# Kernel tuning notes

Hardware: AMD Instinct MI355X
Metric: run time of the kernel (lower is better)

## Reference

```python
"""Hybrid streaming-encoder residual block (Hymba-style parallel head groups).

One layer (DEPTH = 1) of a macaron trunk:
  x <- x + 1/2 * SwiGLU_1(RMSNorm(x))
  h  = RMSNorm(x)
  [x_m | z_m | x_r | y_r] = h @ W_in              (one combined input projection)
  y_m = mLSTM head group (4 heads, chunkwise-parallel matrix memory)
  y_r = RG-LRU channel group (4 block-diagonal groups, causal conv + scan)
  x <- x + concat[RMSNorm(y_m), RMSNorm(y_r)] @ W_out (one output projection)
  x <- x + 1/2 * SwiGLU_2(RMSNorm(x))
  out = RMSNorm_final(x)
Inputs: x (BATCH, SEQ, D_MODEL) float32 plus per-layer parameters stacked on a
leading DEPTH axis. Output: (BATCH, SEQ, D_MODEL).
All mixers are causal in time (per frame), hence also chunk-causal for CHUNK = 64.
"""
import jax, jax.numpy as jnp
from jax import lax

D_MODEL = 1024
BATCH = 4
SEQ = 8192
DEPTH = 1

CHUNK = 64
D_MIX = 2 * D_MODEL
D_MLSTM = D_MIX // 2
D_RGLRU = D_MIX - D_MLSTM
MLSTM_HEADS = 4
MLSTM_HEAD_DIM = D_MLSTM // MLSTM_HEADS
QKV_BLOCK = 4
RGLRU_BLOCKS = 4
RGLRU_BLOCK_W = D_RGLRU // RGLRU_BLOCKS
CONV_W = 4
RGLRU_C = 8.0
D_FF = 2816
EPS = 1e-6
M_INIT = -1e30


def rmsnorm(x, g):
    xf = x.astype(jnp.float32)
    y = xf * lax.rsqrt(jnp.mean(xf * xf, axis=-1, keepdims=True) + EPS) * g.astype(jnp.float32)
    return y.astype(x.dtype)


def swiglu(x, wg, wu, wd):
    return (jax.nn.silu(x @ wg) * (x @ wu)) @ wd


def causal_dwconv(x, w, b):
    s = x.shape[1]
    xp = jnp.pad(x, ((0, 0), (CONV_W - 1, 0), (0, 0)))
    y = b
    for tap in range(CONV_W):
        y = y + w[tap] * xp[:, tap:tap + s]
    return y


def blockdiag(x, w):
    bsz, s, _ = x.shape
    nb, bi, bo = w.shape
    y = jnp.einsum('bsni,nio->bsno', x.reshape(bsz, s, nb, bi), w)
    return y.reshape(bsz, s, nb * bo)


def _mlstm_chunk_step(carry, inp):
    c_mem, n_mem, m_prev = carry
    q, k, v, ig, lf = inp
    L = q.shape[2]
    b = jnp.cumsum(lf, axis=-1)
    g = b[..., -1]
    causal = jnp.tril(jnp.ones((L, L), dtype=bool))
    dlog = b[..., :, None] - b[..., None, :] + ig[..., None, :]
    dlog = jnp.where(causal, dlog, -jnp.inf)
    inter = b + m_prev[..., None]
    m_row = jnp.maximum(inter, jnp.max(dlog, axis=-1))
    s = jnp.einsum('bhid,bhjd->bhij', q, k) * jnp.exp(dlog - m_row[..., None])
    inter_w = jnp.exp(inter - m_row)
    num = (jnp.einsum('bhij,bhjd->bhid', s, v)
           + inter_w[..., None] * jnp.einsum('bhvk,bhik->bhiv', c_mem, q))
    den = jnp.sum(s, axis=-1) + inter_w * jnp.einsum('bhk,bhik->bhi', n_mem, q)
    h = num / jnp.maximum(jnp.abs(den), jnp.exp(-m_row))[..., None]
    w = g[..., None] - b + ig
    m_new = jnp.maximum(g + m_prev, jnp.max(w, axis=-1))
    decay = jnp.exp(g + m_prev - m_new)
    wk = jnp.exp(w - m_new[..., None])
    c_new = decay[..., None, None] * c_mem + jnp.einsum('bhjv,bhjk->bhvk', v * wk[..., None], k)
    n_new = decay[..., None] * n_mem + jnp.einsum('bhj,bhjk->bhk', wk, k)
    return (c_new, n_new, m_new), h


def mlstm_group(x_m, z_m, conv_w, conv_b, wq, wk, wv, w_gates, b_gates, ln_w, skip):
    bsz, s, _ = x_m.shape
    H, dh = MLSTM_HEADS, MLSTM_HEAD_DIM
    nc = s // CHUNK
    xc = jax.nn.silu(causal_dwconv(x_m, conv_w, conv_b))
    q = blockdiag(xc, wq)
    k = blockdiag(xc, wk)
    v = blockdiag(x_m, wv)
    gates = (jnp.concatenate([q, k, v], axis=-1) @ w_gates + b_gates).astype(jnp.float32)
    ig = gates[..., :H]
    lf = jax.nn.log_sigmoid(gates[..., H:])

    def to_chunks(t):
        return t.astype(jnp.float32).reshape(bsz, nc, CHUNK, H, dh).transpose(1, 0, 3, 2, 4)

    def gate_chunks(t):
        return t.reshape(bsz, nc, CHUNK, H).transpose(1, 0, 3, 2)

    xs = (to_chunks(q), to_chunks(k) * (dh ** -0.5), to_chunks(v), gate_chunks(ig), gate_chunks(lf))
    carry0 = (jnp.zeros((bsz, H, dh, dh), jnp.float32),
              jnp.zeros((bsz, H, dh), jnp.float32),
              jnp.full((bsz, H), M_INIT, jnp.float32))
    _, hs = lax.scan(_mlstm_chunk_step, carry0, xs)
    h = hs.transpose(1, 0, 3, 2, 4).reshape(bsz, s, H, dh)
    mu = jnp.mean(h, axis=-1, keepdims=True)
    var = jnp.mean(jnp.square(h - mu), axis=-1, keepdims=True)
    hn = (h - mu) * lax.rsqrt(var + EPS) * ln_w.astype(jnp.float32).reshape(H, dh)
    hn = hn.reshape(bsz, s, D_MLSTM).astype(x_m.dtype)
    return (hn + skip * xc) * jax.nn.silu(z_m)


def _lin_combine(left, right):
    a_l, b_l = left
    a_r, b_r = right
    return a_l * a_r, a_r * b_l + b_r


def rglru_group(x_r, y_r, conv_w, conv_b, w_a, b_a, w_x, b_x, lam):
    xc = causal_dwconv(x_r, conv_w, conv_b)
    r = jax.nn.sigmoid((blockdiag(xc, w_a) + b_a).astype(jnp.float32))
    i = jax.nn.sigmoid((blockdiag(xc, w_x) + b_x).astype(jnp.float32))
    log_a = RGLRU_C * r * jax.nn.log_sigmoid(lam.astype(jnp.float32))
    a = jnp.exp(log_a)
    u = jnp.sqrt(-jnp.expm1(2.0 * log_a)) * (i * xc.astype(jnp.float32))
    _, h = lax.associative_scan(_lin_combine, (a, u), axis=1)
    return h.astype(x_r.dtype) * jax.nn.gelu(y_r)


def setup_inputs(seed: int = 0) -> dict:
    key = jax.random.key(seed)
    ks = iter(jax.random.split(key, 48))
    Ly = DEPTH
    H = MLSTM_HEADS

    def nrm(shape, scale):
        return jax.random.normal(next(ks), shape, jnp.float32) * scale

    def gain(shape):
        return 1.0 + nrm(shape, 0.02)

    x = nrm((BATCH, SEQ, D_MODEL), 1.0)
    norm_ffn1 = gain((Ly, D_MODEL))
    ffn1_wg = nrm((Ly, D_MODEL, D_FF), D_MODEL ** -0.5)
    ffn1_wu = nrm((Ly, D_MODEL, D_FF), D_MODEL ** -0.5)
    ffn1_wd = nrm((Ly, D_FF, D_MODEL), D_FF ** -0.5)
    norm_mix = gain((Ly, D_MODEL))
    w_in = nrm((Ly, D_MODEL, 2 * D_MLSTM + 2 * D_RGLRU), D_MODEL ** -0.5)
    m_conv_w = nrm((Ly, CONV_W, D_MLSTM), CONV_W ** -0.5)
    m_conv_b = nrm((Ly, D_MLSTM), 0.02)
    nqb = D_MLSTM // QKV_BLOCK
    m_wq = nrm((Ly, nqb, QKV_BLOCK, QKV_BLOCK), QKV_BLOCK ** -0.5)
    m_wk = nrm((Ly, nqb, QKV_BLOCK, QKV_BLOCK), QKV_BLOCK ** -0.5)
    m_wv = nrm((Ly, nqb, QKV_BLOCK, QKV_BLOCK), QKV_BLOCK ** -0.5)
    m_w_gates = nrm((Ly, 3 * D_MLSTM, 2 * H), (3 * D_MLSTM) ** -0.5)
    i_bias = nrm((Ly, H), 0.1)
    f_bias = jnp.linspace(3.0, 6.0, H, dtype=jnp.float32) + nrm((Ly, H), 0.1)
    m_b_gates = jnp.concatenate([i_bias, f_bias], axis=-1)
    m_ln_w = gain((Ly, D_MLSTM))
    m_skip = gain((Ly, D_MLSTM))
    r_conv_w = nrm((Ly, CONV_W, D_RGLRU), CONV_W ** -0.5)
    r_conv_b = nrm((Ly, D_RGLRU), 0.02)
    r_w_a = nrm((Ly, RGLRU_BLOCKS, RGLRU_BLOCK_W, RGLRU_BLOCK_W), RGLRU_BLOCK_W ** -0.5)
    r_b_a = nrm((Ly, D_RGLRU), 0.02)
    r_w_x = nrm((Ly, RGLRU_BLOCKS, RGLRU_BLOCK_W, RGLRU_BLOCK_W), RGLRU_BLOCK_W ** -0.5)
    r_b_x = nrm((Ly, D_RGLRU), 0.02)
    a0 = jax.random.uniform(next(ks), (Ly, D_RGLRU), jnp.float32, minval=0.9, maxval=0.999)
    sa = a0 ** (1.0 / RGLRU_C)
    r_lam = jnp.log(sa) - jnp.log1p(-sa)
    out_norm_m = gain((Ly, D_MLSTM))
    out_norm_r = gain((Ly, D_RGLRU))
    w_out = nrm((Ly, D_MIX, D_MODEL), D_MIX ** -0.5)
    norm_ffn2 = gain((Ly, D_MODEL))
    ffn2_wg = nrm((Ly, D_MODEL, D_FF), D_MODEL ** -0.5)
    ffn2_wu = nrm((Ly, D_MODEL, D_FF), D_MODEL ** -0.5)
    ffn2_wd = nrm((Ly, D_FF, D_MODEL), D_FF ** -0.5)
    norm_final = gain((D_MODEL,))
    return {"x": x, "norm_ffn1": norm_ffn1, "ffn1_wg": ffn1_wg, "ffn1_wu": ffn1_wu,
            "ffn1_wd": ffn1_wd, "norm_mix": norm_mix, "w_in": w_in,
            "m_conv_w": m_conv_w, "m_conv_b": m_conv_b, "m_wq": m_wq, "m_wk": m_wk,
            "m_wv": m_wv, "m_w_gates": m_w_gates, "m_b_gates": m_b_gates,
            "m_ln_w": m_ln_w, "m_skip": m_skip, "r_conv_w": r_conv_w,
            "r_conv_b": r_conv_b, "r_w_a": r_w_a, "r_b_a": r_b_a, "r_w_x": r_w_x,
            "r_b_x": r_b_x, "r_lam": r_lam, "out_norm_m": out_norm_m,
            "out_norm_r": out_norm_r, "w_out": w_out, "norm_ffn2": norm_ffn2,
            "ffn2_wg": ffn2_wg, "ffn2_wu": ffn2_wu, "ffn2_wd": ffn2_wd,
            "norm_final": norm_final}


def reference(x, norm_ffn1, ffn1_wg, ffn1_wu, ffn1_wd, norm_mix, w_in, m_conv_w, m_conv_b,
              m_wq, m_wk, m_wv, m_w_gates, m_b_gates, m_ln_w, m_skip, r_conv_w, r_conv_b,
              r_w_a, r_b_a, r_w_x, r_b_x, r_lam, out_norm_m, out_norm_r, w_out, norm_ffn2,
              ffn2_wg, ffn2_wu, ffn2_wd, norm_final):
    split_at = [D_MLSTM, 2 * D_MLSTM, 2 * D_MLSTM + D_RGLRU]
    for l in range(DEPTH):
        x = x + 0.5 * swiglu(rmsnorm(x, norm_ffn1[l]), ffn1_wg[l], ffn1_wu[l], ffn1_wd[l])
        h = rmsnorm(x, norm_mix[l])
        proj = h @ w_in[l]
        x_m, z_m, x_r, y_r = jnp.split(proj, split_at, axis=-1)
        out_m = mlstm_group(x_m, z_m, m_conv_w[l], m_conv_b[l], m_wq[l], m_wk[l], m_wv[l],
                            m_w_gates[l], m_b_gates[l], m_ln_w[l], m_skip[l]).astype(x.dtype)
        out_r = rglru_group(x_r, y_r, r_conv_w[l], r_conv_b[l], r_w_a[l], r_b_a[l],
                            r_w_x[l], r_b_x[l], r_lam[l]).astype(x.dtype)
        mixed = jnp.concatenate([rmsnorm(out_m, out_norm_m[l]),
                                 rmsnorm(out_r, out_norm_r[l])], axis=-1)
        x = x + mixed @ w_out[l]
        x = x + 0.5 * swiglu(rmsnorm(x, norm_ffn2[l]), ffn2_wg[l], ffn2_wu[l], ffn2_wd[l])
    return rmsnorm(x, norm_final)
```

## Files before the change

kernel.hip:

```cpp
#include <hip/hip_runtime.h>
#include <hip/hip_cooperative_groups.h>
#include <cstdio>
#include <cstdint>
namespace cg = cooperative_groups;

#define LAS __attribute__((address_space(3)))
typedef unsigned short bf16_t;
typedef short bf16x8 __attribute__((ext_vector_type(8)));
typedef float f32x4 __attribute__((ext_vector_type(4)));
typedef unsigned u32x4 __attribute__((ext_vector_type(4)));
typedef unsigned u32x2 __attribute__((ext_vector_type(2)));

constexpr int T = 32768, D = 1024, FF = 2816, SEQ = 8192, NB = 4;
constexpr float EPS = 1e-6f;
constexpr size_t MiB = 1u << 20;
constexpr size_t WS_SSA = 0, WS_SSB = 2 * MiB, WS_SSC = 4 * MiB, WS_SSD = 6 * MiB;
constexpr size_t WS_GATES = 8 * MiB;
constexpr size_t WS_AGG = 9 * MiB;
constexpr size_t WS_BAR = 14 * MiB;
constexpr size_t WS_C8 = 12 * MiB;
constexpr size_t WS_WG8 = 11 * MiB;
constexpr size_t WS_WGU1 = 16 * MiB;
constexpr size_t WS_WD1 = WS_WGU1 + 11 * MiB;
constexpr size_t WS_WIN = WS_WD1 + 11 * MiB / 2;
// ... 327 lines not shown
            const int g = e / 256, k0 = (e % 256) * 8;
            float o[8];
#pragma unroll
            for (int j = 0; j < 8; ++j) {
                float v = 0.f;
                if (g < 8) { const int k = k0 + j, c = k & 1023, n = c >> 2, i = c & 3;
                    if (k < 1024) { for (int oo = 0; oo < 4; ++oo) v += wq[n * 16 + i * 4 + oo] * Wg[(size_t)(4 * n + oo) * 8 + g] + wk[n * 16 + i * 4 + oo] * Wg[(size_t)(1024 + 4 * n + oo) * 8 + g]; }
                    else { for (int oo = 0; oo < 4; ++oo) v += wv[n * 16 + i * 4 + oo] * Wg[(size_t)(2048 + 4 * n + oo) * 8 + g]; } }
                o[j] = v;
            }
            *(u32x4*)(WG8 + (size_t)g * 2048 + k0) = pack8(o);
        }
    }
    if (blockIdx.x == 0) { float* C8 = (float*)(ws + WS_C8); const float* lam = a.in[I_LAM]; for (int e = tid; e < 1024; e += 512) C8[e] = 8.0f * logsig_acc_(lam[e]); }
    {
        const float* x = a.in[I_X]; bf16_t* XB = (bf16_t*)(ws + WS_XB); float* SS = (float*)(ws + WS_SSA);
        for (int m = gw; m < T; m += NGW) {
            const f32x4* xr = (const f32x4*)(x + (size_t)m * D) + lane;
            f32x4 v[4]; float s = 0.f;
#pragma unroll
            for (int j = 0; j < 4; ++j) { v[j] = xr[64 * j]; s += (v[j][0] * v[j][0] + v[j][1] * v[j][1]) + (v[j][2] * v[j][2] + v[j][3] * v[j][3]); }
            s = wave_sum(s);
            u32x2* o8 = (u32x2*)(XB + (size_t)m * D) + lane;
#pragma unroll
            for (int j = 0; j < 4; ++j) { u32x2 w; w.x = pk2(v[j][0], v[j][1]); w.y = pk2(v[j][2], v[j][3]); o8[64 * j] = w; }
            if (lane < 16) SS[(size_t)m * 16 + lane] = (lane == 0) ? s : 0.f;
        }
    }
}

template <bool SILU> __device__ __forceinline__ void conv_part(const bf16_t* in, bf16_t* out, const float* cw, const float* cb, int t0, int c0) {
    float w[4][8], b[8];
#pragma unroll
    for (int tap = 0; tap < 4; ++tap) { const f32x4 p = *(const f32x4*)(cw + tap * D + c0), q = *(const f32x4*)(cw + tap * D + c0 + 4); for (int j = 0; j < 4; ++j) { w[tap][j] = p[j]; w[tap][4 + j] = q[j]; } }
    { const f32x4 p = *(const f32x4*)(cb + c0), q = *(const f32x4*)(cb + c0 + 4); for (int j = 0; j < 4; ++j) { b[j] = p[j]; b[4 + j] = q[j]; } }
    float h0[8], h1[8], h2[8];
    const bool first = (t0 % SEQ) == 0;
    if (first) { for (int j = 0; j < 8; ++j) { h0[j] = 0.f; h1[j] = 0.f; h2[j] = 0.f; } }
    else {
        unpack8(*(const u32x4*)(in + (size_t)(t0 - 3) * D + c0), h0); unpack8(*(const u32x4*)(in + (size_t)(t0 - 2) * D + c0), h1); unpack8(*(const u32x4*)(in + (size_t)(t0 - 1) * D + c0), h2);
    }
    u32x4 cur[8];
#pragma unroll
    for (int i = 0; i < 8; ++i) cur[i] = *(const u32x4*)(in + (size_t)(t0 + i) * D + c0);
#pragma unroll
    for (int i = 0; i < 8; ++i) {
        float x[8], y[8]; unpack8(cur[i], x);
#pragma unroll
        for (int j = 0; j < 8; ++j) { float v = b[j] + w[0][j] * h0[j] + w[1][j] * h1[j] + w[2][j] * h2[j] + w[3][j] * x[j]; y[j] = SILU ? siluf_(v) : v; h0[j] = h1[j]; h1[j] = h2[j]; h2[j] = x[j]; }
        *(u32x4*)(out + (size_t)(t0 + i) * D + c0) = pack8(y);
    }
}
__device__ __forceinline__ void p4_conv(const Args& a) {
    unsigned char* ws = a.ws; const int tid = opaque_tid(), cgp = tid & 127, ts = tid >> 7;
    for (int u = blockIdx.x; u < T / 32; u += gridDim.x) {
        const int t0 = u * 32 + ts * 8, c0 = cgp * 8;
        conv_part<true>((const bf16_t*)(ws + WS_XM), (bf16_t*)(ws + WS_XC), a.in[I_MCW], a.in[I_MCB], t0, c0);
        conv_part<false>((const bf16_t*)(ws + WS_XR), (bf16_t*)(ws + WS_XB), a.in[I_RCW], a.in[I_RCB], t0, c0);
    }
}

__device__ __forceinline__ void p6_rg_agg(const Args& a) {
    unsigned char* ws = a.ws; const int tid = opaque_tid();
    const unsigned* LOGA = (const unsigned*)(ws + WS_XR); const unsigned* U = (const unsigned*)(ws + WS_U); float* AGG = (float*)(ws + WS_AGG);
    for (int tile = blockIdx.x; tile < 256; tile += gridDim.x) {
        const size_t row0 = (size_t)tile * 128;
        float sl0 = 0.f, sl1 = 0.f, h0 = 0.f, h1 = 0.f;
        for (int i0 = 0; i0 < 128; i0 += 16) {
            unsigned la[16], uu[16];
#pragma unroll
            for (int i = 0; i < 16; ++i) { la[i] = LOGA[(row0 + i0 + i) * 512 + tid]; uu[i] = U[(row0 + i0 + i) * 512 + tid]; }
#pragma unroll
            for (int i = 0; i < 16; ++i) { const float l0 = bflo(la[i]), l1 = bfhi(la[i]); sl0 += l0; sl1 += l1; h0 = __expf(l0) * h0 + bflo(uu[i]); h1 = __expf(l1) * h1 + bfhi(uu[i]); }
        }
        f32x4 o = {sl0, h0, sl1, h1};
        *(f32x4*)(AGG + ((size_t)tile * 1024 + 2 * tid) * 2) = o;
    }
}

template <int CTRL, int RMASK> __device__ __forceinline__ float dppf(float old, float src) {
    return __builtin_bit_cast(float, __builtin_amdgcn_update_dpp(__builtin_bit_cast(int, old), __builtin_bit_cast(int, src), CTRL, RMASK, 0xf, false));
}
__device__ __forceinline__ float readlane_f(float v, int l) { return __builtin_bit_cast(float, __builtin_amdgcn_readlane(__builtin_bit_cast(int, v), l)); }
namespace ml {
constexpr int QP = 264, SP = 72;
constexpr int O_QS = 0, O_KS = 33792, O_SS = 67584, O_VT = 76800, O_VW = 81408, O_CS = 86016, O_OSM = 102912, O_TAB = 111360, O_WTS = 113920, O_END = 126208;
}
__device__ __forceinline__ void p6_mlstm(const Args& a, unsigned char* lds) {
    using namespace ml;
    unsigned char* ws = a.ws;
    const int tid = opaque_tid(), lane = tid & 63, w = __builtin_amdgcn_readfirstlane(tid >> 6), fr = lane & 15, fq = lane >> 4;
    bf16_t* Qs = (bf16_t*)(lds + O_QS); bf16_t* Ks = (bf16_t*)(lds + O_KS); bf16_t* Ss = (bf16_t*)(lds + O_SS);
    bf16_t* Vt = (bf16_t*)(lds + O_VT); bf16_t* Vw = (bf16_t*)(lds + O_VW); bf16_t* Cs = (bf16_t*)(lds + O_CS);
    float* Osm = (float*)(lds + O_OSM); float* TAB = (float*)(lds + O_TAB); float* WTS = (float*)(lds + O_WTS);
    const bf16_t* XC = (const bf16_t*)(ws + WS_XC); const bf16_t* XM = (const bf16_t*)(ws + WS_XM); const float* GATES = (const float*)(ws + WS_GATES);
    bf16_t* HM = (bf16_t*)(ws + WS_XB);
    for (int unit = blockIdx.x; unit < 256; unit += gridDim.x) {
        const int xcd = unit & 7, idx = unit >> 3, bh = xcd * 2 + (idx >> 4), vs = idx & 15, b = bh >> 2, h = bh & 3;
        __syncthreads();
        for (int e = tid; e < 64 * SP / 2; e += 512) ((unsigned*)Ss)[e] = 0u;
        for (int e = tid; e < 32 * SP / 2; e += 512) { const int row = e / (SP / 2); ((unsigned*)Vt)[e] = (row == 16) ? 0x3F803F80u : 0u; ((unsigned*)Vw)[e] = 0u; }
        for (int e = tid; e < 32 * QP / 2; e += 512) ((unsigned*)Cs)[e] = 0u;
        for (int e = tid; e < 1024; e += 512) { const int g = e >> 4, bb = (e >> 2) & 3, aa = e & 3; const float* wq = a.in[I_WQ] + (h * 64 + g) * 16; const float* wk = a.in[I_WK] + (h * 64 + g) * 16;
            float v = 0.f; for (int o = 0; o < 4; ++o) v += wq[bb * 4 + o] * wk[aa * 4 + o]; WTS[e] = v * 0.0625f; }
        for (int e = tid; e < 1024; e += 512) WTS[2048 + e] = a.in[I_WV][h * 1024 + e];
        f32x4 Cacc[2][2];
#pragma unroll
        for (int i = 0; i < 2; ++i)
#pragma unroll
            for (int j = 0; j < 2; ++j) Cacc[i][j] = (f32x4){0.f, 0.f, 0.f, 0.f};
        const int srow = tid >> 5, scol = (tid & 31) * 8;
        const int vrow = tid >> 1, vhalf = tid & 1;
        const size_t tbase = (size_t)b * SEQ;
        u32x4 xr[4], xmr = (u32x4){0u, 0u, 0u, 0u}; float gi, gf;
        {
            const size_t t0 = tbase;
#pragma unroll
            for (int i = 0; i < 4; ++i) xr[i] = *(const u32x4*)(XC + (t0 + srow + 16 * i) * D + h * 256 + scol);
            if (tid < 128) xmr = *(const u32x4*)(XM + (t0 + vrow) * D + h * 256 + vs * 16 + vhalf * 8);
            gi = GATES[(t0 + lane) * 8 + h]; gf = GATES[(t0 + lane) * 8 + 4 + h];
        }
        __syncthreads();
        float vreg[8], decay = 0.f, m_cur = -1e30f;
#pragma unroll
        for (int e = 0; e < 8; ++e) vreg[e] = 0.f;
        constexpr int NC = SEQ / 64;
        for (int c = -1; c < NC; ++c) {
            float* tab = TAB + (c & 1) * 320;
            if (c >= 0) {
            __syncthreads();
            {
#define S_DECODE(li, it, jt) do { if ((li) < 4) { it = 3; jt = (li); } else if ((li) < 7) { it = 2; jt = (li) - 4; } else if ((li) < 9) { it = 1; jt = (li) - 7; } else { it = 0; jt = 0; } } while (0)
#define S_EPI(it, jt, sv) do { const int i_ = (it) * 16 + fr, j0_ = (jt) * 16 + fq * 4; const float rf_ = tab[i_]; float o_[4]; \
        _Pragma("unroll") for (int e = 0; e < 4; ++e) { const int j_ = j0_ + e; o_[e] = (j_ <= i_) ? sv[e] * __expf(rf_ + tab[64 + j_]) : 0.f; } \
        u32x2 wv_; wv_.x = pk2(o_[0], o_[1]); wv_.y = pk2(o_[2], o_[3]); *(u32x2*)(Ss + i_ * SP + j0_) = wv_; } while (0)
                {
                    int it0, jt0, it1 = 0, jt1 = 0; S_DECODE(w, it0, jt0);
                    const bool two = (w < 2); if (two) S_DECODE(w + 8, it1, jt1);
                    f32x4 sA = (f32x4){0.f, 0.f, 0.f, 0.f}, sB = sA, tA = sA, tB = sA;
                    const bf16_t* k0p = Ks + (jt0 * 16 + fr) * QP + fq * 8; const bf16_t* q0p = Qs + (it0 * 16 + fr) * QP + fq * 8;
                    const bf16_t* k1p = Ks + (jt1 * 16 + fr) * QP + fq * 8; const bf16_t* q1p = Qs + (it1 * 16 + fr) * QP + fq * 8;
#pragma unroll
                    for (int ks = 0; ks < 8; ks += 2) {
                        sA = __builtin_amdgcn_mfma_f32_16x16x32_bf16(*(const bf16x8*)(k0p + ks * 32), *(const bf16x8*)(q0p + ks * 32), sA, 0, 0, 0);
                        sB = __builtin_amdgcn_mfma_f32_16x16x32_bf16(*(const bf16x8*)(k0p + ks * 32 + 32), *(const bf16x8*)(q0p + ks * 32 + 32), sB, 0, 0, 0);
                        if (two) {
                            tA = __builtin_amdgcn_mfma_f32_16x16x32_bf16(*(const bf16x8*)(k1p + ks * 32), *(const bf16x8*)(q1p + ks * 32), tA, 0, 0, 0);
                            tB = __builtin_amdgcn_mfma_f32_16x16x32_bf16(*(const bf16x8*)(k1p + ks * 32 + 32), *(const bf16x8*)(q1p + ks * 32 + 32), tB, 0, 0, 0);
                        }
                    }
                    const f32x4 s0 = sA + sB; S_EPI(it0, jt0, s0);
                    if (two) { const f32x4 s1 = tA + tB; S_EPI(it1, jt1, s1); }
                }
#undef S_DECODE
#undef S_EPI
                if (tid < 128) {
                    const float wk = tab[256 + vrow];
#pragma unroll
                    for (int e = 0; e < 8; ++e) Vw[(vhalf * 8 + e) * SP + vrow] = (bf16_t)(pk2(vreg[e] * wk, 0.f) & 0xffffu);
                } else if (tid < 192) { Vw[16 * SP + (tid - 128)] = (bf16_t)(pk2(tab[256 + tid - 128], 0.f) & 0xffffu); }
            }
            __syncthreads();
            {
                const int rt = w & 3, vt = w >> 2;
                f32x4 a1 = (f32x4){0.f, 0.f, 0.f, 0.f}, a2 = (f32x4){0.f, 0.f, 0.f, 0.f};
#pragma unroll
                for (int ks = 0; ks < 2; ++ks) {
                    const bf16x8 sa_ = *(const bf16x8*)(Ss + (rt * 16 + fr) * SP + ks * 32 + fq * 8);
                    const bf16x8 vb = *(const bf16x8*)(Vt + (vt * 16 + fr) * SP + ks * 32 + fq * 8);
                    a1 = __builtin_amdgcn_mfma_f32_16x16x32_bf16(sa_, vb, a1, 0, 0, 0);
                }
#pragma unroll
                for (int ks = 0; ks < 8; ++ks) {
                    const bf16x8 qa = *(const bf16x8*)(Qs + (rt * 16 + fr) * QP + ks * 32 + fq * 8);
                    const bf16x8 cb = *(const bf16x8*)(Cs + (vt * 16 + fr) * QP + ks * 32 + fq * 8);
                    a2 = __builtin_amdgcn_mfma_f32_16x16x32_bf16(qa, cb, a2, 0, 0, 0);
                }
#pragma unroll
                for (int e = 0; e < 4; ++e) { const int i = rt * 16 + fq * 4 + e; Osm[i * 33 + vt * 16 + fr] = a1[e] + tab[128 + i] * a2[e]; }
            }
            {
#pragma unroll
                for (int kl = 0; kl < 2; ++kl)
#pragma unroll
                    for (int vt = 0; vt < 2; ++vt) Cacc[kl][vt] = Cacc[kl][vt] * decay;
#pragma unroll
                for (int kl = 0; kl < 2; ++kl) {
                    const int kcol = (2 * w + kl) * 16 + fr;
#pragma unroll
                    for (int ks = 0; ks < 2; ++ks) {
                        bf16x8 ka;
#pragma unroll
                        for (int e = 0; e < 8; ++e) ka[e] = (short)Ks[(ks * 32 + fq * 8 + e) * QP + kcol];
#pragma unroll
                        for (int vt = 0; vt < 2; ++vt) {
                            const bf16x8 vb = *(const bf16x8*)(Vw + (vt * 16 + fr) * SP + ks * 32 + fq * 8);
                            Cacc[kl][vt] = __builtin_amdgcn_mfma_f32_16x16x32_bf16(ka, vb, Cacc[kl][vt], 0, 0, 0);
                        }
                    }
                }
            }
            }
            u32x4 qpk[4]; float vnx[8], decay_n = 0.f, m_nx = m_cur;
            if (c + 1 < NC) {
                const int lg0 = (tid & 31) * 2;
                f32x4 Wq[2][4];
#pragma unroll
                for (int g2 = 0; g2 < 2; ++g2)
#pragma unroll
                    for (int i = 0; i < 4; ++i) Wq[g2][i] = *(const f32x4*)(WTS + (lg0 + g2) * 16 + i * 4);
#pragma unroll
                for (int i = 0; i < 4; ++i) {
                    float x[8]; unpack8(xr[i], x);
                    float q[8];
#pragma unroll
                    for (int g2 = 0; g2 < 2; ++g2) {
                        const f32x4 qq = Wq[g2][0] * x[4 * g2] + Wq[g2][1] * x[4 * g2 + 1] + Wq[g2][2] * x[4 * g2 + 2] + Wq[g2][3] * x[4 * g2 + 3];
                        for (int j = 0; j < 4; ++j) q[4 * g2 + j] = qq[j];
                    }
                    qpk[i] = pack8(q);
                }
                if (tid < 128) {
                    float x[8]; unpack8(xmr, x);
                    const int lgv = vs * 4 + vhalf * 2;
#pragma unroll
                    for (int g2 = 0; g2 < 2; ++g2) {
                        const float* Wv = WTS + 2048 + (lgv + g2) * 16;
#pragma unroll
                        for (int o = 0; o < 4; ++o) vnx[4 * g2 + o] = Wv[0 * 4 + o] * x[4 * g2] + Wv[1 * 4 + o] * x[4 * g2 + 1] + Wv[2 * 4 + o] * x[4 * g2 + 2] + Wv[3 * 4 + o] * x[4 * g2 + 3];
                    }
                }
                float sa = gf, sc = gi;
#define SCAN_STEP(CTRL, RM) do { const float ao = dppf<CTRL, RM>(0.f, sa), co = dppf<CTRL, RM>(-INFINITY, sc); sc = fmaxf(co + sa, sc); sa = ao + sa; } while (0)
                SCAN_STEP(0x111, 0xf); SCAN_STEP(0x112, 0xf); SCAN_STEP(0x114, 0xf); SCAN_STEP(0x118, 0xf);
                SCAN_STEP(0x142, 0xa);
                SCAN_STEP(0x143, 0xc);
#undef SCAN_STEP
                const float Mi = fmaxf(m_cur + sa, sc);
                const float gtot = readlane_f(sa, 63); m_nx = readlane_f(Mi, 63);
                decay_n = __expf(gtot + m_cur - m_nx);
                if (w == 0) {
                    float* tn = TAB + ((c + 1) & 1) * 320;
                    tn[lane] = sa - Mi; tn[64 + lane] = gi - sa; tn[128 + lane] = __expf(sa + m_cur - Mi); tn[192 + lane] = __expf(-Mi); tn[256 + lane] = __expf(gtot - sa + gi - m_nx);
                }
            }
            if (c >= 0) {
            __syncthreads();
            {
#pragma unroll
                for (int kl = 0; kl < 2; ++kl)
#pragma unroll
                    for (int vt = 0; vt < 2; ++vt) {
                        u32x2 wv; wv.x = pk2(Cacc[kl][vt][0], Cacc[kl][vt][1]); wv.y = pk2(Cacc[kl][vt][2], Cacc[kl][vt][3]);
                        *(u32x2*)(Cs + (vt * 16 + fr) * QP + (2 * w + kl) * 16 + fq * 4) = wv;
                    }
                const int i = tid >> 3, vp = (tid & 7) * 2;
                const float den = Osm[i * 33 + 16], dn = fmaxf(fabsf(den), tab[192 + i]);
                const float rdn = __builtin_amdgcn_rcpf(dn); const float h0 = Osm[i * 33 + vp] * rdn, h1 = Osm[i * 33 + vp + 1] * rdn;
                *(unsigned*)(HM + ((size_t)(bh * 16 + vs) * SEQ + (size_t)c * 64 + i) * 16 + vp) = pk2(h0, h1);
            }
            }
            if (c + 1 < NC) {
#pragma unroll
                for (int i = 0; i < 4; ++i) { const int r = srow + 16 * i; *(u32x4*)(Qs + r * QP + scol) = qpk[i]; *(u32x4*)(Ks + r * QP + scol) = xr[i]; }
                if (tid < 128) {
#pragma unroll
                    for (int e = 0; e < 8; ++e) { Vt[(vhalf * 8 + e) * SP + vrow] = (bf16_t)(pk2(vnx[e], 0.f) & 0xffffu); vreg[e] = vnx[e]; }
                }
                decay = decay_n; m_cur = m_nx;
                if (c + 2 < NC) {
                    const size_t t2 = tbase + (size_t)(c + 2) * 64;
#pragma unroll
                    for (int i = 0; i < 4; ++i) xr[i] = *(const u32x4*)(XC + (t2 + srow + 16 * i) * D + h * 256 + scol);
                    if (tid < 128) xmr = *(const u32x4*)(XM + (t2 + vrow) * D + h * 256 + vs * 16 + vhalf * 8);
                    gi = GATES[(t2 + lane) * 8 + h]; gf = GATES[(t2 + lane) * 8 + 4 + h];
                }
            }
        }
    }
}

__device__ __forceinline__ void p6_mlstm_tok(const Args& a, unsigned char* lds) {
    using namespace ml;
    unsigned char* ws = a.ws;
    const int tid = opaque_tid(), lane = tid & 63, w = __builtin_amdgcn_readfirstlane(tid >> 6), fr = lane & 15, fq = lane >> 4;
    bf16_t* Qs = (bf16_t*)(lds + O_QS); bf16_t* Ks = (bf16_t*)(lds + O_KS); bf16_t* Ss = (bf16_t*)(lds + O_SS);
    bf16_t* Vt = (bf16_t*)(lds + O_VT); bf16_t* Vw = (bf16_t*)(lds + O_VW); bf16_t* Cs = (bf16_t*)(lds + O_CS);
    float* Osm = (float*)(lds + O_OSM); float* TAB = (float*)(lds + O_TAB); float* WTS = (float*)(lds + O_WTS);
    const bf16_t* XC = (const bf16_t*)(ws + WS_XC); const bf16_t* XM = (const bf16_t*)(ws + WS_XM); const float* GATES = (const float*)(ws + WS_GATES);
    bf16_t* HM = (bf16_t*)(ws + WS_XB);
    for (int unit = blockIdx.x; unit < 256; unit += gridDim.x) {
        const int xcd = unit & 7, idx = unit >> 3, bh = xcd * 2 + (idx >> 4), vs = idx & 15, b = bh >> 2, h = bh & 3;
        __syncthreads();
        for (int e = tid; e < 64 * SP / 2; e += 512) ((unsigned*)Ss)[e] = 0u;
        for (int e = tid; e < 32 * SP / 2; e += 512) { const int row = e / (SP / 2); ((unsigned*)Vt)[e] = (row == 16) ? 0x3F803F80u : 0u; ((unsigned*)Vw)[e] = 0u; }
        for (int e = tid; e < 32 * QP / 2; e += 512) ((unsigned*)Cs)[e] = 0u;
        for (int e = tid; e < 3 * 64 * 16; e += 512) { const int m = e / 1024, r = e % 1024; const float* src = (m == 0) ? a.in[I_WQ] : (m == 1 ? a.in[I_WK] : a.in[I_WV]); WTS[e] = src[h * 1024 + r] * (m == 1 ? 0.0625f : 1.0f); }
        f32x4 Cacc[2][2];
#pragma unroll
        for (int i = 0; i < 2; ++i)
#pragma unroll
            for (int j = 0; j < 2; ++j) Cacc[i][j] = (f32x4){0.f, 0.f, 0.f, 0.f};
        float m_prev = -1e30f;
        float Ct[8], Nt[8];
#pragma unroll
        for (int j = 0; j < 8; ++j) { Ct[j] = 0.f; Nt[j] = 0.f; }
        const int srow = tid >> 5, scol = (tid & 31) * 8;
        const int vrow = tid >> 1, vhalf = tid & 1;
        const size_t tbase = (size_t)b * SEQ;
        u32x4 xr[4], xmr = (u32x4){0u, 0u, 0u, 0u}; float gi, gf;
        {
            const size_t t0 = tbase;
#pragma unroll
            for (int i = 0; i < 4; ++i) xr[i] = *(const u32x4*)(XC + (t0 + srow + 16 * i) * D + h * 256 + scol);
            if (tid < 128) xmr = *(const u32x4*)(XM + (t0 + vrow) * D + h * 256 + vs * 16 + vhalf * 8);
            gi = GATES[(t0 + lane) * 8 + h]; gf = GATES[(t0 + lane) * 8 + 4 + h];
        }
        __syncthreads();
        for (int c = 0; c < SEQ / 64; ++c) {
            const size_t t0 = tbase + (size_t)c * 64;
            float* tab = TAB;
            float vreg[8];
            {
                const int lg0 = (tid & 31) * 2;
                f32x4 Wq[2][4], Wk[2][4];
#pragma unroll
                for (int g2 = 0; g2 < 2; ++g2)
#pragma unroll
                    for (int i = 0; i < 4; ++i) { Wq[g2][i] = *(const f32x4*)(WTS + (lg0 + g2) * 16 + i * 4); Wk[g2][i] = *(const f32x4*)(WTS + 1024 + (lg0 + g2) * 16 + i * 4); }
#pragma unroll
                for (int i = 0; i < 4; ++i) {
                    float x[8]; unpack8(xr[i], x);
                    float q[8], k[8];
#pragma unroll
                    for (int g2 = 0; g2 < 2; ++g2) {
                        const f32x4 qq = Wq[g2][0] * x[4 * g2] + Wq[g2][1] * x[4 * g2 + 1] + Wq[g2][2] * x[4 * g2 + 2] + Wq[g2][3] * x[4 * g2 + 3];
                        const f32x4 kk = Wk[g2][0] * x[4 * g2] + Wk[g2][1] * x[4 * g2 + 1] + Wk[g2][2] * x[4 * g2 + 2] + Wk[g2][3] * x[4 * g2 + 3];
                        for (int j = 0; j < 4; ++j) { q[4 * g2 + j] = qq[j]; k[4 * g2 + j] = kk[j]; }
                    }
                    const int r = srow + 16 * i;
                    *(u32x4*)(Qs + r * QP + scol) = pack8(q); *(u32x4*)(Ks + r * QP + scol) = pack8(k);
                }
                if (tid < 128) {
                    float x[8]; unpack8(xmr, x);
                    const int lgv = vs * 4 + vhalf * 2;
#pragma unroll
                    for (int g2 = 0; g2 < 2; ++g2) {
                        const float* Wv = WTS + 2048 + (lgv + g2) * 16;
#pragma unroll
                        for (int o = 0; o < 4; ++o) vreg[4 * g2 + o] = Wv[0 * 4 + o] * x[4 * g2] + Wv[1 * 4 + o] * x[4 * g2 + 1] + Wv[2 * 4 + o] * x[4 * g2 + 2] + Wv[3 * 4 + o] * x[4 * g2 + 3];
                    }
#pragma unroll
                    for (int e = 0; e < 8; ++e) Vt[(vhalf * 8 + e) * SP + vrow] = (bf16_t)(pk2(vreg[e], 0.f) & 0xffffu);
                }
            }
            float sa = gf, sc = gi;
#pragma unroll
            for (int d = 1; d < 64; d <<= 1) { const float ao = __shfl_up(sa, d), co = __shfl_up(sc, d); if (lane >= d) { sc = fmaxf(co + sa, sc); sa = ao + sa; } }
// ... 173 lines not shown
        unsigned* bar = b.bar;
        __builtin_amdgcn_s_waitcnt(0);
        unsigned nloc = b.st[0], nx = b.st[1];
        if (nloc == 0u) { xcd_barrier_complete(bar, b.x, nloc, nx); b.st[0] = nloc; b.st[1] = nx; }
        const unsigned old = xb_add(&bar[XB_XSUB(b.x)], 1u);
        const unsigned gen = old / nloc;
        if (old + 1u == (gen + 1u) * nloc) {
            __builtin_amdgcn_fence(__ATOMIC_RELEASE, "agent");
            asm volatile("s_waitcnt vmcnt(0)" ::: "memory");
            const unsigned og = xb_add(&bar[XB_TOP], 1u);
            const unsigned tg = og / nx;
            if (og + 1u == (tg + 1u) * nx) xb_add(&bar[XB_TOPGEN], 1u);
            else XB_SPIN(xb_ld(&bar[XB_TOPGEN]) == tg, bar);
            __builtin_amdgcn_fence(__ATOMIC_ACQUIRE, "agent");
            xb_add(&bar[XB_XGEN(b.x)], 1u);
            asm volatile("s_waitcnt vmcnt(0)" ::: "memory");
        } else {
            XB_SPIN(xb_ld(&bar[XB_XGEN(b.x)]) == gen, bar);
            __builtin_amdgcn_fence(__ATOMIC_ACQUIRE, "agent");
            asm volatile("s_waitcnt vmcnt(0)" ::: "memory");
        }
    }
    __syncthreads();
}
#define GSYNC() xcd_barrier(xbar)
__global__ void __launch_bounds__(512, 2) mk_fwd(Args args) {
    extern __shared__ __attribute__((aligned(16))) unsigned char lds_raw[];
    cg::grid_group grid = cg::this_grid();
    LAS unsigned char* lds = (LAS unsigned char*)lds_raw;
    unsigned char* ws = args.ws;
    const int G = gridDim.x, bid = blockIdx.x;
    volatile LAS unsigned* xst = (volatile LAS unsigned*)(lds + (LDS_BYTES - 64));
    if (threadIdx.x == 0) { xst[0] = 0u; xst[1] = 0u; }
    __syncthreads();
    const XcdBarrier xbar = xcd_barrier_post((unsigned*)(ws + WS_BAR), xst);
    bf16_t* XB = (bf16_t*)(ws + WS_XB); bf16_t* ACT = (bf16_t*)(ws + WS_R1);
#ifndef NO_P0
    p0_prologue(args, lds_raw);
#endif
    asm volatile("s_waitcnt vmcnt(0)" ::: "memory"); __threadfence(); grid.sync();
#ifndef NO_P1
    { const pg8::Gemm gUp1{XB, (const bf16_t*)(ws + WS_WGU1), 1024, 1024, 1 << 30, 0, 0, 0}; pg8::StaticOrder S; S.init(T, 2 * FF, G, bid); pg8::EpiSwiGLU E{ACT, (const float*)(ws + WS_SSA)}; pg8::gemm_phase(lds, gUp1, S, E); }
#endif
    GSYNC();
#ifndef NO_P2
    { const pg8::Gemm gDn1{ACT, (const bf16_t*)(ws + WS_WD1), FF, FF, 1 << 30, 0, 0, 0}; pg8::StaticOrder S; S.init(T, D, G, bid); pg8::EpiResid E{args.in[I_X], args.out, XB, (float*)(ws + WS_SSB), 0.5f}; pg8::gemm_phase(lds, gDn1, S, E); }
#endif
    GSYNC();
#ifndef NO_P3
    { const pg8::Gemm gIn{XB, (const bf16_t*)(ws + WS_WIN), 1024, 1024, 1 << 30, 0, 0, 0}; pg8::StaticOrder S; S.init(T, 4096, G, bid); pg8::EpiProj E{(bf16_t*)(ws + WS_XM), (const float*)(ws + WS_SSB)}; pg8::gemm_phase(lds, gIn, S, E); }
#endif
    GSYNC();
#ifndef NO_P4
    p4_conv(args);
#endif
    GSYNC();
#ifndef NO_P5
    {
        const pg8::Gemm gRg{XB  , (const bf16_t*)(ws + WS_WRG), 256, 1024, 1 << 30, 0, 1, 512};
        const pg8::Gemm gGt{(const bf16_t*)(ws + WS_XC), (const bf16_t*)(ws + WS_WG8), 2048, 1024, 16, (long)WS_XM - (long)WS_XC - 16 * 128, 0, 0};
        pg8::EpiGates Eg{(float*)(ws + WS_GATES), args.in[I_BGATES]};
        pg8::EpiRg Er{XB, args.in[I_RBA], args.in[I_RBX], (const float*)(ws + WS_C8), (bf16_t*)(ws + WS_XR), (bf16_t*)(ws + WS_U)};
        if (G == 256) {
#ifndef NO_P5G
            if (bid < 128) { pg8::ListOrder S{bid, 1, 0}; pg8::gemm_phase(lds, gGt, S, Eg); }
#endif
#ifndef NO_P5R
            if (bid >= 128) { pg8::ListOrder S{(bid - 128) * 8, 8, 3}; pg8::gemm_phase(lds, gRg, S, Er); }
#endif
        } else {
#ifndef NO_P5G
            for (int u = bid; u < 128; u += G) { pg8::ListOrder S{u, 1, 0}; pg8::gemm_phase(lds, gGt, S, Eg); }
#endif
#ifndef NO_P5R
            for (int u = bid; u < 128; u += G) { pg8::ListOrder S{u * 8, 8, 3}; pg8::gemm_phase(lds, gRg, S, Er); }
#endif
        }
    }
#endif
    GSYNC();
#ifndef NO_P6A
    p6_rg_agg(args);
#endif
#ifndef NO_P6
    p6_mlstm(args, lds_raw);
#endif
    GSYNC();
#ifndef NO_P7A
    p7_mlstm_fin(args);
#endif
#ifndef NO_P7B
    p7_rg_fin(args, lds_raw);
#endif
    GSYNC();
#ifndef NO_P8
    { const pg8::Gemm gOut{(const bf16_t*)(ws + WS_ZM)  , (const bf16_t*)(ws + WS_WOUT), 2048, 1024, 16, (long)(64 * MiB) - 16 * 128, 0, 0}; pg8::StaticOrder S; S.init(T, D, G, bid); pg8::EpiResid E{args.out, args.out, XB, (float*)(ws + WS_SSC), 1.0f}; pg8::gemm_phase(lds, gOut, S, E); }
#endif
    GSYNC();
#ifndef NO_P9
    { const pg8::Gemm gUp2{XB, (const bf16_t*)(ws + WS_WGU2), 1024, 1024, 1 << 30, 0, 0, 0}; pg8::StaticOrder S; S.init(T, 2 * FF, G, bid); pg8::EpiSwiGLU E{ACT, (const float*)(ws + WS_SSC)}; pg8::gemm_phase(lds, gUp2, S, E); }
#endif
    GSYNC();
#ifndef NO_P10
    { const pg8::Gemm gDn2{ACT, (const bf16_t*)(ws + WS_WD2), FF, FF, 1 << 30, 0, 0, 0}; pg8::StaticOrder S; S.init(T, D, G, bid); pg8::EpiResid E{args.out, args.out, nullptr, (float*)(ws + WS_SSD), 0.5f}; pg8::gemm_phase(lds, gDn2, S, E); }
#endif
    GSYNC();
#ifndef NO_P11
    p11_final(args);
#endif
}

extern "C" void kernel_launch(void* const* d_in, const int* in_sizes, int n_in, void* d_out, int out_size, void* d_ws, size_t ws_size, hipStream_t stream) {
    static int grid = 0;
    if (grid == 0) {
        if (n_in != 31 || in_sizes[0] != T * D || out_size != T * D || ws_size < WS_END) { fprintf(stderr, "kernel_launch: unexpected shapes (n_in %d, in0 %d, out %d, ws %zu)\n", n_in, n_in > 0 ? in_sizes[0] : -1, out_size, ws_size); grid = -1; return; }
        int dev = 0, cus = 0, per_cu = 0;
        if (hipGetDevice(&dev) != hipSuccess || hipDeviceGetAttribute(&cus, hipDeviceAttributeMultiprocessorCount, dev) != hipSuccess) { grid = -1; return; }
        if (hipFuncSetAttribute((const void*)mk_fwd, hipFuncAttributeMaxDynamicSharedMemorySize, LDS_BYTES) != hipSuccess) { fprintf(stderr, "kernel_launch: hipFuncSetAttribute failed\n"); grid = -1; return; }
        if (hipOccupancyMaxActiveBlocksPerMultiprocessor(&per_cu, (const void*)mk_fwd, 512, LDS_BYTES) != hipSuccess || per_cu < 1) { fprintf(stderr, "kernel_launch: occupancy query says %d\n", per_cu); (void)hipGetLastError(); grid = -1; return; }
        grid = cus;
    }
    if (grid < 0) return;
    if (hipMemsetAsync((char*)d_ws + WS_BAR, 0, 16384, stream) != hipSuccess) { fprintf(stderr, "kernel_launch: memset of barrier words failed\n"); return; }
    Args a{};
    for (int i = 0; i < 31; ++i) a.in[i] = (const float*)d_in[i];
    a.out = (float*)d_out; a.ws = (unsigned char*)d_ws;
    void* kargs[] = {&a};
    hipError_t e = hipLaunchCooperativeKernel((const void*)mk_fwd, dim3(grid), dim3(512), kargs, LDS_BYTES, stream);
    if (e != hipSuccess) fprintf(stderr, "kernel_launch: cooperative launch failed: %s (grid %d)\n", hipGetErrorString(e), grid);
}
```

Baseline: 2.691 ms.

## Precompute mLSTM intra-chunk QK scores in a separate parallel phase

Adds a new phase that computes the raw intra-chunk Q·K^T score tiles for every (batch, head, chunk) in parallel and writes them to scratch workspace as bf16. The sequential mLSTM scan then prefetches these scores alongside its other inputs and only applies the decay and causal mask, removing the per-chunk score MFMA and one barrier from the serial critical path. In exchange it adds an extra grid sync, global writes and reads of about 40 MB of score data, and the scores are now rounded to bf16 before the exponential scaling, which changes numerics slightly. The scratch layout is spread over three workspace regions, which risks overlapping other buffers.

```diff
diff --git a/kernel.hip b/kernel.hip
--- a/kernel.hip
+++ b/kernel.hip
@@ -433,10 +433,79 @@
     return __builtin_bit_cast(float, __builtin_amdgcn_update_dpp(__builtin_bit_cast(int, old), __builtin_bit_cast(int, src), CTRL, RMASK, 0xf, false));
 }
 __device__ __forceinline__ float readlane_f(float v, int l) { return __builtin_bit_cast(float, __builtin_amdgcn_readlane(__builtin_bit_cast(int, v), l)); }
+
 namespace ml {
 constexpr int QP = 264, SP = 72;
 constexpr int O_QS = 0, O_KS = 33792, O_SS = 67584, O_VT = 76800, O_VW = 81408, O_CS = 86016, O_OSM = 102912, O_TAB = 111360, O_WTS = 113920, O_END = 126208;
 }
+__device__ __forceinline__ unsigned char* sraw_ptr(unsigned char* ws, int u) {
+    return u < 1600 ? ws + (size_t)u * 5120 : (u < 2000 ? ws + 62 * MiB + (size_t)(u - 1600) * 5120 : ws + 12 * MiB + 512 * 1024 + (size_t)(u - 2000) * 5120);
+}
+__device__ __forceinline__ void p5b_sraw(const Args& a, unsigned char* lds) {
+    using namespace ml;
+    unsigned char* ws = a.ws;
+    const int tid = opaque_tid(), lane = tid & 63, w = __builtin_amdgcn_readfirstlane(tid >> 6), fr = lane & 15, fq = lane >> 4;
+    bf16_t* Qs = (bf16_t*)(lds + O_QS); bf16_t* Ks = (bf16_t*)(lds + O_KS); float* WTS = (float*)(lds + O_WTS);
+    const bf16_t* XC = (const bf16_t*)(ws + WS_XC);
+    const int srow = tid >> 5, scol = (tid & 31) * 8;
+    for (int g = blockIdx.x; g < 256; g += gridDim.x) {
+        const int bh = g >> 4, c0 = (g & 15) * 8, b = bh >> 2, h = bh & 3;
+        __syncthreads();
+        for (int e = tid; e < 1024; e += 512) { const int gg = e >> 4, bb = (e >> 2) & 3, aa = e & 3; const float* wq = a.in[I_WQ] + (h * 64 + gg) * 16; const float* wk = a.in[I_WK] + (h * 64 + gg) * 16;
+            float v = 0.f; for (int o = 0; o < 4; ++o) v += wq[bb * 4 + o] * wk[aa * 4 + o]; WTS[e] = v * 0.0625f; }
+        __syncthreads();
+        const int lg0 = (tid & 31) * 2;
+        f32x4 Wq[2][4];
+#pragma unroll
+        for (int g2 = 0; g2 < 2; ++g2)
+#pragma unroll
+            for (int i = 0; i < 4; ++i) Wq[g2][i] = *(const f32x4*)(WTS + (lg0 + g2) * 16 + i * 4);
+        for (int cc = 0; cc < 8; ++cc) {
+            const int c = c0 + cc; const size_t t0 = (size_t)b * SEQ + (size_t)c * 64;
+            u32x4 xr[4];
+#pragma unroll
+            for (int i = 0; i < 4; ++i) xr[i] = *(const u32x4*)(XC + (t0 + srow + 16 * i) * D + h * 256 + scol);
+#pragma unroll
+            for (int i = 0; i < 4; ++i) {
+                float x[8]; unpack8(xr[i], x);
+                float q[8];
+#pragma unroll
+                for (int g2 = 0; g2 < 2; ++g2) {
+                    const f32x4 qq = Wq[g2][0] * x[4 * g2] + Wq[g2][1] * x[4 * g2 + 1] + Wq[g2][2] * x[4 * g2 + 2] + Wq[g2][3] * x[4 * g2 + 3];
+                    for (int j = 0; j < 4; ++j) q[4 * g2 + j] = qq[j];
+                }
+                const int r = srow + 16 * i;
+                *(u32x4*)(Qs + r * QP + scol) = pack8(q); *(u32x4*)(Ks + r * QP + scol) = xr[i];
+            }
+            __syncthreads();
+            {
+                unsigned char* sp = sraw_ptr(ws, bh * 128 + c);
+#define S_DECODE(li, it, jt) do { if ((li) < 4) { it = 3; jt = (li); } else if ((li) < 7) { it = 2; jt = (li) - 4; } else if ((li) < 9) { it = 1; jt = (li) - 7; } else { it = 0; jt = 0; } } while (0)
+#define S_EPI(li, sv) do { u32x2 wv_; wv_.x = pk2(sv[0], sv[1]); wv_.y = pk2(sv[2], sv[3]); *(u32x2*)(sp + (li) * 512 + lane * 8) = wv_; } while (0)
+                int it0, jt0, it1 = 0, jt1 = 0; S_DECODE(w, it0, jt0);
+                const bool two = (w < 2); if (two) S_DECODE(w + 8, it1, jt1);
+                f32x4 sA = (f32x4){0.f, 0.f, 0.f, 0.f}, sB = sA, tA = sA, tB = sA;
+                const bf16_t* k0p = Ks + (jt0 * 16 + fr) * QP + fq * 8; const bf16_t* q0p = Qs + (it0 * 16 + fr) * QP + fq * 8;
+                const bf16_t* k1p = Ks + (jt1 * 16 + fr) * QP + fq * 8; const bf16_t* q1p = Qs + (it1 * 16 + fr) * QP + fq * 8;
+#pragma unroll
+                for (int ks = 0; ks < 8; ks += 2) {
+                    sA = __builtin_amdgcn_mfma_f32_16x16x32_bf16(*(const bf16x8*)(k0p + ks * 32), *(const bf16x8*)(q0p + ks * 32), sA, 0, 0, 0);
+                    sB = __builtin_amdgcn_mfma_f32_16x16x32_bf16(*(const bf16x8*)(k0p + ks * 32 + 32), *(const bf16x8*)(q0p + ks * 32 + 32), sB, 0, 0, 0);
+                    if (two) {
+                        tA = __builtin_amdgcn_mfma_f32_16x16x32_bf16(*(const bf16x8*)(k1p + ks * 32), *(const bf16x8*)(q1p + ks * 32), tA, 0, 0, 0);
+                        tB = __builtin_amdgcn_mfma_f32_16x16x32_bf16(*(const bf16x8*)(k1p + ks * 32 + 32), *(const bf16x8*)(q1p + ks * 32 + 32), tB, 0, 0, 0);
+                    }
+                }
+                const f32x4 s0 = sA + sB; S_EPI(w, s0);
+                if (two) { const f32x4 s1 = tA + tB; S_EPI(w + 8, s1); }
+#undef S_DECODE
+#undef S_EPI
+            }
+            __syncthreads();
+        }
+    }
+}
+
 __device__ __forceinline__ void p6_mlstm(const Args& a, unsigned char* lds) {
     using namespace ml;
     unsigned char* ws = a.ws;
@@ -464,53 +533,22 @@
         const int vrow = tid >> 1, vhalf = tid & 1;
         const size_t tbase = (size_t)b * SEQ;
         u32x4 xr[4], xmr = (u32x4){0u, 0u, 0u, 0u}; float gi, gf;
+        u32x2 sr0 = (u32x2){0u, 0u}, sr1 = (u32x2){0u, 0u};
         {
             const size_t t0 = tbase;
 #pragma unroll
             for (int i = 0; i < 4; ++i) xr[i] = *(const u32x4*)(XC + (t0 + srow + 16 * i) * D + h * 256 + scol);
             if (tid < 128) xmr = *(const u32x4*)(XM + (t0 + vrow) * D + h * 256 + vs * 16 + vhalf * 8);
             gi = GATES[(t0 + lane) * 8 + h]; gf = GATES[(t0 + lane) * 8 + 4 + h];
+            const unsigned char* sp = sraw_ptr(ws, bh * 128);
+            sr0 = *(const u32x2*)(sp + tid * 8); if (tid < 128) sr1 = *(const u32x2*)(sp + 4096 + tid * 8);
         }
         __syncthreads();
-        float vreg[8], decay = 0.f, m_cur = -1e30f;
-#pragma unroll
-        for (int e = 0; e < 8; ++e) vreg[e] = 0.f;
+        float decay = 0.f, m_cur = -1e30f;
         constexpr int NC = SEQ / 64;
         for (int c = -1; c < NC; ++c) {
             float* tab = TAB + (c & 1) * 320;
             if (c >= 0) {
-            __syncthreads();
-            {
-#define S_DECODE(li, it, jt) do { if ((li) < 4) { it = 3; jt = (li); } else if ((li) < 7) { it = 2; jt = (li) - 4; } else if ((li) < 9) { it = 1; jt = (li) - 7; } else { it = 0; jt = 0; } } while (0)
-#define S_EPI(it, jt, sv) do { const int i_ = (it) * 16 + fr, j0_ = (jt) * 16 + fq * 4; const float rf_ = tab[i_]; float o_[4]; \
-        _Pragma("unroll") for (int e = 0; e < 4; ++e) { const int j_ = j0_ + e; o_[e] = (j_ <= i_) ? sv[e] * __expf(rf_ + tab[64 + j_]) : 0.f; } \
-        u32x2 wv_; wv_.x = pk2(o_[0], o_[1]); wv_.y = pk2(o_[2], o_[3]); *(u32x2*)(Ss + i_ * SP + j0_) = wv_; } while (0)
-                {
-                    int it0, jt0, it1 = 0, jt1 = 0; S_DECODE(w, it0, jt0);
-                    const bool two = (w < 2); if (two) S_DECODE(w + 8, it1, jt1);
-                    f32x4 sA = (f32x4){0.f, 0.f, 0.f, 0.f}, sB = sA, tA = sA, tB = sA;
-                    const bf16_t* k0p = Ks + (jt0 * 16 + fr) * QP + fq * 8; const bf16_t* q0p = Qs + (it0 * 16 + fr) * QP + fq * 8;
-                    const bf16_t* k1p = Ks + (jt1 * 16 + fr) * QP + fq * 8; const bf16_t* q1p = Qs + (it1 * 16 + fr) * QP + fq * 8;
-#pragma unroll
-                    for (int ks = 0; ks < 8; ks += 2) {
-                        sA = __builtin_amdgcn_mfma_f32_16x16x32_bf16(*(const bf16x8*)(k0p + ks * 32), *(const bf16x8*)(q0p + ks * 32), sA, 0, 0, 0);
-                        sB = __builtin_amdgcn_mfma_f32_16x16x32_bf16(*(const bf16x8*)(k0p + ks * 32 + 32), *(const bf16x8*)(q0p + ks * 32 + 32), sB, 0, 0, 0);
-                        if (two) {
-                            tA = __builtin_amdgcn_mfma_f32_16x16x32_bf16(*(const bf16x8*)(k1p + ks * 32), *(const bf16x8*)(q1p + ks * 32), tA, 0, 0, 0);
-                            tB = __builtin_amdgcn_mfma_f32_16x16x32_bf16(*(const bf16x8*)(k1p + ks * 32 + 32), *(const bf16x8*)(q1p + ks * 32 + 32), tB, 0, 0, 0);
-                        }
-                    }
-                    const f32x4 s0 = sA + sB; S_EPI(it0, jt0, s0);
-                    if (two) { const f32x4 s1 = tA + tB; S_EPI(it1, jt1, s1); }
-                }
-#undef S_DECODE
-#undef S_EPI
-                if (tid < 128) {
-                    const float wk = tab[256 + vrow];
-#pragma unroll
-                    for (int e = 0; e < 8; ++e) Vw[(vhalf * 8 + e) * SP + vrow] = (bf16_t)(pk2(vreg[e] * wk, 0.f) & 0xffffu);
-                } else if (tid < 192) { Vw[16 * SP + (tid - 128)] = (bf16_t)(pk2(tab[256 + tid - 128], 0.f) & 0xffffu); }
-            }
             __syncthreads();
             {
                 const int rt = w & 3, vt = w >> 2;
@@ -614,10 +652,21 @@
             if (c + 1 < NC) {
 #pragma unroll
                 for (int i = 0; i < 4; ++i) { const int r = srow + 16 * i; *(u32x4*)(Qs + r * QP + scol) = qpk[i]; *(u32x4*)(Ks + r * QP + scol) = xr[i]; }
+                if (c < 0) __syncthreads();
+                const float* tn = TAB + ((c + 1) & 1) * 320;
                 if (tid < 128) {
-#pragma unroll
-                    for (int e = 0; e < 8; ++e) { Vt[(vhalf * 8 + e) * SP + vrow] = (bf16_t)(pk2(vnx[e], 0.f) & 0xffffu); vreg[e] = vnx[e]; }
-                }
+                    const float wk = tn[256 + vrow];
+#pragma unroll
+                    for (int e = 0; e < 8; ++e) { Vt[(vhalf * 8 + e) * SP + vrow] = (bf16_t)(pk2(vnx[e], 0.f) & 0xffffu); Vw[(vhalf * 8 + e) * SP + vrow] = (bf16_t)(pk2(vnx[e] * wk, 0.f) & 0xffffu); }
+                } else if (tid < 192) { Vw[16 * SP + (tid - 128)] = (bf16_t)(pk2(tn[256 + tid - 128], 0.f) & 0xffffu); }
+#define SS_ITEM(li, sr) do { int it_, jt_; if ((li) < 4) { it_ = 3; jt_ = (li); } else if ((li) < 7) { it_ = 2; jt_ = (li) - 4; } else if ((li) < 9) { it_ = 1; jt_ = (li) - 7; } else { it_ = 0; jt_ = 0; } \
+        const int i_ = it_ * 16 + fr, j0_ = jt_ * 16 + fq * 4; const float rf_ = tn[i_]; const f32x4 cf_ = *(const f32x4*)(tn + 64 + j0_); \
+        const float sv_[4] = {bflo((sr).x), bfhi((sr).x), bflo((sr).y), bfhi((sr).y)}; float o_[4]; \
+        _Pragma("unroll") for (int e = 0; e < 4; ++e) o_[e] = (j0_ + e <= i_) ? sv_[e] * __expf(rf_ + cf_[e]) : 0.f; \
+        u32x2 wv_; wv_.x = pk2(o_[0], o_[1]); wv_.y = pk2(o_[2], o_[3]); *(u32x2*)(Ss + i_ * SP + j0_) = wv_; } while (0)
+                SS_ITEM(w, sr0);
+                if (w < 2) SS_ITEM(w + 8, sr1);
+#undef SS_ITEM
                 decay = decay_n; m_cur = m_nx;
                 if (c + 2 < NC) {
                     const size_t t2 = tbase + (size_t)(c + 2) * 64;
@@ -625,6 +674,8 @@
                     for (int i = 0; i < 4; ++i) xr[i] = *(const u32x4*)(XC + (t2 + srow + 16 * i) * D + h * 256 + scol);
                     if (tid < 128) xmr = *(const u32x4*)(XM + (t2 + vrow) * D + h * 256 + vs * 16 + vhalf * 8);
                     gi = GATES[(t2 + lane) * 8 + h]; gf = GATES[(t2 + lane) * 8 + 4 + h];
+                    const unsigned char* sp = sraw_ptr(ws, bh * 128 + c + 2);
+                    sr0 = *(const u32x2*)(sp + tid * 8); if (tid < 128) sr1 = *(const u32x2*)(sp + 4096 + tid * 8);
                 }
             }
         }
@@ -964,6 +1015,8 @@
 #ifndef NO_P6A
     p6_rg_agg(args);
 #endif
+    p5b_sraw(args, lds_raw);
+    GSYNC();
 #ifndef NO_P6
     p6_mlstm(args, lds_raw);
 #endif
```

Measured after the change: 2.585 ms. 1.04x faster.
